# Kernel optimization log

Measured on AMD Instinct MI355X. Metric: run time of the kernel, lower is better.

The kernel has to match this reference:

```python
import jax
import jax.numpy as jnp
from jax import lax
import numpy as np

D_MODEL = 1024
BATCH = 8
SEQ = 4096
DEPTH = 4

GRID_W = 64
CTX_LEN = 256
EPS = 1e-6
N_BRANCH = 4
BRANCH_W = D_MODEL // 2

CONV_W = BRANCH_W
CONV_K = 3
LRU_W = BRANCH_W
LRU_HEADS = 8
LRU_HD = LRU_W // LRU_HEADS
LRU_CONV_K = 4
LRU_C = 8.0
CMLP_W = BRANCH_W
CMLP_GROUPS = 4
CMLP_GD = CMLP_W // CMLP_GROUPS
CHUNK = 128
MLA_HEADS = 8
QK_NOPE = 64
QK_ROPE = 32
V_HD = BRANCH_W // MLA_HEADS
Q_LORA = 384
KV_LORA = 256
MLA_SCALE = (QK_NOPE + QK_ROPE) ** -0.5
ROPE_THETA = 10000.0
Q_BLOCK = 128
D_FF = -(-8 * D_MODEL // (3 * 256)) * 256

SPLIT_SIZES = (LRU_W, KV_LORA, QK_ROPE, LRU_W, Q_LORA, CONV_W, CONV_W, CONV_W, CMLP_W, CMLP_W, N_BRANCH * D_MODEL)
IN_W = sum(SPLIT_SIZES)
CTX_STATE_COLS = LRU_W + KV_LORA + QK_ROPE


def rms_norm(x, g):
    x32 = x.astype(jnp.float32)
    y = x32 * lax.rsqrt(jnp.mean(x32 * x32, axis=-1, keepdims=True) + EPS)
    return (y * g.astype(jnp.float32)).astype(x.dtype)


def layer_norm(x, g, b):
    x32 = x.astype(jnp.float32)
    mu = jnp.mean(x32, axis=-1, keepdims=True)
    var = jnp.mean(jnp.square(x32 - mu), axis=-1, keepdims=True)
    y = (x32 - mu) * lax.rsqrt(var + EPS) * g.astype(jnp.float32) + b.astype(jnp.float32)
    return y.astype(x.dtype)


def modulate(h, shift, scale):
    return h * (1 + scale) + shift


def split_cols(z, sizes):
    idx = tuple(int(i) for i in np.cumsum(sizes)[:-1])
    return jnp.split(z, idx, axis=-1)


def dwconv(x, w, pad_left):
    k, ch = w.shape
    return lax.conv_general_dilated(
        x, w[:, None, :].astype(x.dtype), window_strides=(1,),
        padding=((pad_left, k - 1 - pad_left),),
        dimension_numbers=('NWC', 'WIO', 'NWC'), feature_group_count=ch)


def axial_rope_tables(row, col):
    n_freq = QK_ROPE // 4
    inv = ROPE_THETA ** (-jnp.arange(n_freq, dtype=jnp.float32) / n_freq)
    ang_r = row.astype(jnp.float32)[:, None] * inv
    ang_c = col.astype(jnp.float32)[:, None] * inv
    return jnp.cos(ang_r), jnp.sin(ang_r), jnp.cos(ang_c), jnp.sin(ang_c)


def _rotate(x, cos, sin):
    m = x.shape[-1] // 2
    x1, x2 = x[..., :m], x[..., m:]
    cos = cos.astype(x.dtype)
    sin = sin.astype(x.dtype)
    return jnp.concatenate([x1 * cos - x2 * sin, x1 * sin + x2 * cos], axis=-1)


def axial_rope(x, cos_r, sin_r, cos_c, sin_c):
    half = QK_ROPE // 2
    return jnp.concatenate([_rotate(x[..., :half], cos_r, sin_r), _rotate(x[..., half:], cos_c, sin_c)], axis=-1)


def short_conv_mixer(a_b, a_c, a_x, w_conv):
    return a_b * dwconv(a_c * a_x, w_conv, CONV_K // 2)


def rglru_coeffs(xc, w_a, b_a, w_x, b_x, lam):
    bn, n, _ = xc.shape
    x32 = xc.astype(jnp.float32)
    xh = x32.reshape(bn, n, LRU_HEADS, LRU_HD)
    r = jax.nn.sigmoid(jnp.einsum('blhi,hij->blhj', xh, w_a.astype(jnp.float32)).reshape(bn, n, LRU_W) + b_a.astype(jnp.float32))
    i = jax.nn.sigmoid(jnp.einsum('blhi,hij->blhj', xh, w_x.astype(jnp.float32)).reshape(bn, n, LRU_W) + b_x.astype(jnp.float32))
    log_a = -LRU_C * r * jax.nn.softplus(-lam.astype(jnp.float32))
    a = jnp.exp(log_a)
    b = jnp.sqrt(-jnp.expm1(2.0 * log_a)) * (i * x32)
    return a, b


def _scan_combine(left, right):
    a_l, b_l = left
    a_r, b_r = right
    return a_l * a_r, a_r * b_l + b_r


def linear_scan(a, b, h0, reverse):
    if h0 is not None:
        edge = -1 if reverse else 0
        b = b.at[:, edge].add(a[:, edge] * h0)
    return lax.associative_scan(_scan_combine, (a, b), reverse=reverse, axis=1)[1]


def rglru_bidirectional(x_lat, x_ctx, conv_w, conv_b, w_a, b_a, w_x, b_x, lam, need_ctx):
    xl = dwconv(x_lat, conv_w, LRU_CONV_K // 2) + conv_b
    xc = dwconv(x_ctx, conv_w, LRU_CONV_K // 2) + conv_b
    lat_sum = None
    ctx_sum = None
    for d, rev in enumerate((False, True)):
        a_c, b_c = rglru_coeffs(xc, w_a[d], b_a[d], w_x[d], b_x[d], lam[d])
        h_c = linear_scan(a_c, b_c, None, rev)
        h0 = h_c[:, 0] if rev else h_c[:, -1]
        a_l, b_l = rglru_coeffs(xl, w_a[d], b_a[d], w_x[d], b_x[d], lam[d])
        h_l = linear_scan(a_l, b_l, h0, rev)
        lat_sum = h_l if lat_sum is None else lat_sum + h_l
        if need_ctx:
            ctx_sum = h_c if ctx_sum is None else ctx_sum + h_c
    ctx_out = ctx_sum.astype(x_ctx.dtype) if need_ctx else None
    return lat_sum.astype(x_lat.dtype), ctx_out


def chunk_mlp_mixer(u_pre, v_pre, ln_g, ln_b, w_s, b_s):
    bn, n, _ = u_pre.shape
    u = jax.nn.gelu(u_pre)
    v = layer_norm(jax.nn.gelu(v_pre), ln_g, ln_b)
    vc = v.reshape(bn, n // CHUNK, CHUNK, CMLP_GROUPS, CMLP_GD)
    mixed = jnp.einsum('gpq,bnqgd->bnpgd', w_s, vc) + b_s.T[None, None, :, :, None]
    return u * mixed.reshape(bn, n, CMLP_W)


def mla_keys_values(kv_lat, k_rope, kv_norm_g, w_kv_up, rope):
    bn, n, _ = kv_lat.shape
    kv = (rms_norm(kv_lat, kv_norm_g) @ w_kv_up).reshape(bn, n, MLA_HEADS, QK_NOPE + V_HD)
    k_nope, v = kv[..., :QK_NOPE], kv[..., QK_NOPE:]
    if rope is not None:
        k_rope = axial_rope(k_rope, *rope)
    k_rope = jnp.broadcast_to(k_rope[:, :, None, :], (bn, n, MLA_HEADS, QK_ROPE))
    return jnp.concatenate([k_nope, k_rope], axis=-1), v


def mla_queries(q_lat, q_norm_g, w_q_up, rope):
    bn, n, _ = q_lat.shape
    q = (rms_norm(q_lat, q_norm_g) @ w_q_up).reshape(bn, n, MLA_HEADS, QK_NOPE + QK_ROPE)
    if rope is None:
        return q
    return jnp.concatenate([q[..., :QK_NOPE], axial_rope(q[..., QK_NOPE:], *rope)], axis=-1)


def softmax_attention(q, k, v):
    s = jnp.einsum('bqhd,bkhd->bhqk', q, k).astype(jnp.float32) * MLA_SCALE
    p = jax.nn.softmax(s, axis=-1).astype(v.dtype)
    return jnp.einsum('bhqk,bkhd->bqhd', p, v)


def latent_attention(q, k_all, v_all):
    bn, n, h, dk = q.shape
    qb = jnp.moveaxis(q.reshape(bn, n // Q_BLOCK, Q_BLOCK, h, dk), 1, 0)
    ob = lax.map(lambda qq: softmax_attention(qq, k_all, v_all), qb)
    return jnp.moveaxis(ob, 0, 1).reshape(bn, n, h * V_HD)


def merge_branches(ys, gate_pre, w_branch, w_out):
    d = w_out.shape[0]
    g = jax.nn.sigmoid(gate_pre)
    merged = g[..., :d] * (ys[0] @ w_branch[0])
    for n in range(1, N_BRANCH):
        merged = merged + g[..., n * d:(n + 1) * d] * (ys[n] @ w_branch[n])
    return merged @ w_out


def swiglu(h, w1, w3, w2):
    return (jax.nn.silu(h @ w1) * (h @ w3)) @ w2


def setup_inputs(seed: int = 0) -> dict:
    key = jax.random.key(seed)
    k = jax.random.split(key, 32)
    f32 = jnp.float32

    def nrm(i, shape, scale):
        return scale * jax.random.normal(k[i], shape, f32)

    L = DEPTH
    a_target = jax.random.uniform(k[16], (L, 2, LRU_W), f32, 0.9, 0.999)
    a_base = a_target ** (1.0 / LRU_C)
    lam = jnp.log(a_base) - jnp.log1p(-a_base)
    return {
        'x': nrm(0, (BATCH, SEQ, D_MODEL), 1.0),
        'c': nrm(1, (BATCH, D_MODEL), 1.0),
        'ctx': nrm(2, (BATCH, CTX_LEN, D_MODEL), 1.0),
        'c_ctx': nrm(3, (D_MODEL,), 1.0),
        'w_mod': nrm(4, (L, D_MODEL, 6 * D_MODEL), 0.5 * D_MODEL ** -0.5),
        'b_mod': nrm(5, (L, 6 * D_MODEL), 0.01),
        'norm1_g': 1.0 + nrm(6, (L, D_MODEL), 0.05),
        'norm2_g': 1.0 + nrm(7, (L, D_MODEL), 0.05),
        'w_in': nrm(8, (L, D_MODEL, IN_W), D_MODEL ** -0.5),
        'conv_a_w': nrm(9, (L, CONV_K, CONV_W), CONV_K ** -0.5),
        'lru_conv_w': nrm(10, (L, LRU_CONV_K, LRU_W), LRU_CONV_K ** -0.5),
        'lru_conv_b': nrm(11, (L, LRU_W), 0.01),
        'lru_w_a': nrm(12, (L, 2, LRU_HEADS, LRU_HD, LRU_HD), LRU_HD ** -0.5),
        'lru_b_a': nrm(13, (L, 2, LRU_W), 0.01),
        'lru_w_x': nrm(14, (L, 2, LRU_HEADS, LRU_HD, LRU_HD), LRU_HD ** -0.5),
        'lru_b_x': nrm(15, (L, 2, LRU_W), 0.01),
        'lru_lam': lam,
        'cmlp_ln_g': 1.0 + nrm(17, (L, CMLP_W), 0.05),
        'cmlp_ln_b': nrm(18, (L, CMLP_W), 0.01),
        'cmlp_w_s': nrm(19, (L, CMLP_GROUPS, CHUNK, CHUNK), CHUNK ** -0.5),
        'cmlp_b_s': 1.0 + nrm(20, (L, CMLP_GROUPS, CHUNK), 0.05),
        'mla_q_norm_g': 1.0 + nrm(21, (L, Q_LORA), 0.05),
        'mla_kv_norm_g': 1.0 + nrm(22, (L, KV_LORA), 0.05),
        'mla_w_q_up': nrm(23, (L, Q_LORA, MLA_HEADS * (QK_NOPE + QK_ROPE)), Q_LORA ** -0.5),
        'mla_w_kv_up': nrm(24, (L, KV_LORA, MLA_HEADS * (QK_NOPE + V_HD)), KV_LORA ** -0.5),
        'w_branch': nrm(25, (L, N_BRANCH, BRANCH_W, D_MODEL), BRANCH_W ** -0.5),
        'w_out': nrm(26, (L, D_MODEL, D_MODEL), D_MODEL ** -0.5),
        'w_ff1': nrm(27, (L, D_MODEL, D_FF), D_MODEL ** -0.5),
        'w_ff3': nrm(28, (L, D_MODEL, D_FF), D_MODEL ** -0.5),
        'w_ff2': nrm(29, (L, D_FF, D_MODEL), D_FF ** -0.5),
        'final_norm_g': 1.0 + nrm(30, (D_MODEL,), 0.05),
    }


def reference(x, c, ctx, c_ctx, w_mod, b_mod, norm1_g, norm2_g, w_in, conv_a_w,
              lru_conv_w, lru_conv_b, lru_w_a, lru_b_a, lru_w_x, lru_b_x, lru_lam,
              cmlp_ln_g, cmlp_ln_b, cmlp_w_s, cmlp_b_s, mla_q_norm_g, mla_kv_norm_g,
              mla_w_q_up, mla_w_kv_up, w_branch, w_out, w_ff1, w_ff3, w_ff2, final_norm_g):
    d = x.shape[-1]
    n_lat = x.shape[1]
    rows = n_lat // GRID_W
    row = jnp.repeat(jnp.arange(rows), GRID_W)
    col = jnp.tile(jnp.arange(GRID_W), rows)
    rope_k = axial_rope_tables(row, col)
    rope_q = tuple(t[:, None, :] for t in rope_k)
    s_lat = jax.nn.silu(c)
    s_ctx = jax.nn.silu(c_ctx)
    xc = ctx
    for l in range(DEPTH):
        last = l == DEPTH - 1
        sh1, sc1, g1, sh2, sc2, g2 = (m[:, None, :] for m in jnp.split(s_lat @ w_mod[l] + b_mod[l], 6, axis=-1))
        if last:
            sh1c, sc1c = jnp.split(s_ctx @ w_mod[l][:, :2 * d] + b_mod[l][:2 * d], 2, axis=-1)
# ... rest of the reference not shown
```

## Files before the change

### kernel.hip

```cpp
#include <hip/hip_runtime.h>
#include <hip/hip_bf16.h>
#include <hip/hip_cooperative_groups.h>
#include <cstdio>
#include <cstdint>
namespace cg = cooperative_groups;

typedef unsigned short u16;
using bf16x8 = __attribute__((ext_vector_type(8))) short;
using f32x4 = __attribute__((ext_vector_type(4))) float;

#define NB 8
#define SL 4096
#define SC 256
#define ST 4352
#define MTOT 34816
#define DM 1024
#define NTHR 512
#define EPS 1e-6f
#define LDS_BYTES 159744
#define DUP_ATTN 1
#define DUP_C1 1
#define DUP_C2 1
#define DUP_E 1
#define EXTRA_SYNC 0
#define GSYNC() do { xcd_barrier(xb); for (int q_ = 0; q_ < EXTRA_SYNC; ++q_) xcd_barrier(xb); } while (0)
#define DUP_LRU1 1
#define DUP_LRU3 1
#define DUP_PROJ 1

#define OFF_WINA 0
#define OFF_WINB (OFF_WINA + 2560 * 1024)
#define OFF_WGATE (OFF_WINB + 1792 * 1024)
#define OFF_WBR (OFF_WGATE + 4096 * 1024)
#define OFF_WOUT (OFF_WBR + 4 * 1024 * 512)
#define OFF_WFF13 (OFF_WOUT + 1024 * 1024)
#define OFF_WFF2 (OFF_WFF13 + 5632 * 1024)
#define OFF_WQUP (OFF_WFF2 + 1024 * 2816)
#define OFF_WKVUP (OFF_WQUP + 768 * 384)
#define OFF_WS (OFF_WKVUP + 1024 * 256)
#define OFF_WLRU (OFF_WS + 4 * 128 * 128)
#define W_ELEMS (OFF_WLRU + 2 * 8 * 4 * 32 * 64)

struct P {
  const float *x, *c, *ctx, *c_ctx, *w_mod, *b_mod, *norm1_g, *norm2_g, *w_in, *conv_a_w, *lru_conv_w, *lru_conv_b,
      *lru_w_a, *lru_b_a, *lru_w_x, *lru_b_x, *lru_lam, *cmlp_ln_g, *cmlp_ln_b, *cmlp_w_s, *cmlp_b_s, *q_norm_g,
      *kv_norm_g, *w_q_up, *w_kv_up, *w_branch, *w_out, *w_ff1, *w_ff3, *w_ff2, *final_g;
  float *out, *Xc, *mod, *rope;
  float2* summ;
  float* ssq;
  unsigned* bar;
  u16 *W, *H, *Ycat, *R1, *Q, *K, *Vt;
};

__device__ __forceinline__ uint32_t pack2(float a, float b) { uint32_t r; asm("v_cvt_pk_bf16_f32 %0, %1, %2" : "=v"(r) : "v"(a), "v"(b)); return r; }
__device__ __forceinline__ u16 f2bf(float f) { return (u16)(pack2(f, f) & 0xffffu); }
__device__ __forceinline__ float bf2f(u16 h) { return __uint_as_float(((uint32_t)h) << 16); }
__device__ __forceinline__ float sigmoidf_(float x) { return 1.f / (1.f + __expf(-x)); }
__device__ __forceinline__ float sigmoid_rcp_(float x) { return __builtin_amdgcn_rcpf(1.f + __expf(-x)); }
__device__ __forceinline__ float siluf_(float x) { return x * __builtin_amdgcn_rcpf(1.f + __expf(-x)); }
__device__ __forceinline__ float geluf_(float x) {
  float u = 0.7978845608028654f * (x + 0.044715f * x * x * x);
  return x * __builtin_amdgcn_rcpf(1.f + __expf(-2.f * u));
}
__device__ __forceinline__ void unpack8(const uint4& v, float* f) {
  f[0] = __uint_as_float(v.x << 16); f[1] = __uint_as_float(v.x & 0xffff0000u);
  f[2] = __uint_as_float(v.y << 16); f[3] = __uint_as_float(v.y & 0xffff0000u);
  f[4] = __uint_as_float(v.z << 16); f[5] = __uint_as_float(v.z & 0xffff0000u);
  f[6] = __uint_as_float(v.w << 16); f[7] = __uint_as_float(v.w & 0xffff0000u);
}
__device__ __forceinline__ uint4 pack8(const float* f) {
  uint4 v; v.x = pack2(f[0], f[1]); v.y = pack2(f[2], f[3]); v.z = pack2(f[4], f[5]); v.w = pack2(f[6], f[7]); return v;
}
template <int CTRL, int ROWMASK>
__device__ __forceinline__ float dpp0f(float src) {
  return __int_as_float(__builtin_amdgcn_update_dpp(0, __float_as_int(src), CTRL, ROWMASK, 0xf, false));
}
__device__ __forceinline__ float wave_sum(float v) {
  v += dpp0f<0x111, 0xf>(v); v += dpp0f<0x112, 0xf>(v); v += dpp0f<0x114, 0xf>(v); v += dpp0f<0x118, 0xf>(v);
  v += dpp0f<0x142, 0xa>(v); v += dpp0f<0x143, 0xc>(v);
  return __int_as_float(__builtin_amdgcn_readlane(__float_as_int(v), 63));
}
__device__ __forceinline__ float* xrow_ptr(const P& p, int r) {
  int b = r / ST, t = r - b * ST;
  return t < SL ? p.out + ((size_t)(b * SL + t)) * DM : p.Xc + ((size_t)(b * SC + t - SL)) * DM;
}
__device__ __forceinline__ int mod_idx(int r) { int b = r / ST, t = r - b * ST; return t < SL ? b : 8; }

template <int MT>
__device__ __forceinline__ void gemm_main(const u16* __restrict__ A, int lda, const u16* __restrict__ B, int ldb, int K,
                                          u16* lds, f32x4 (&acc)[MT][4]) {
  constexpr int BM = MT * 64;
  constexpr int ASZ = BM * 72, BSZ = 128 * 72, STG = ASZ + BSZ;
  int tid = threadIdx.x; asm volatile("" : "+v"(tid));
  const int lane = tid & 63, wid = tid >> 6, wr = wid >> 1, wc = wid & 1, fr = lane & 15, fq = lane >> 4;
  uint4 ra[MT], rb[2];
  const int nk = K >> 6;
  const int crow = tid >> 3, ckc = (tid & 7) * 8;
#pragma unroll
  for (int i = 0; i < MT; ++i) ra[i] = *(const uint4*)(A + (size_t)(crow + i * 64) * lda + ckc);
#pragma unroll
  for (int i = 0; i < 2; ++i) rb[i] = *(const uint4*)(B + (size_t)(crow + i * 64) * ldb + ckc);
  {
    u16* sa = lds; u16* sb = lds + ASZ;
#pragma unroll
    for (int i = 0; i < MT; ++i) *(uint4*)(sa + (crow + i * 64) * 72 + ckc) = ra[i];
#pragma unroll
    for (int i = 0; i < 2; ++i) *(uint4*)(sb + (crow + i * 64) * 72 + ckc) = rb[i];
  }
  __syncthreads();
  for (int kt = 0; kt < nk; ++kt) {
    const bool more = (kt + 1 < nk);
    if (more) {
      const int k0 = (kt + 1) * 64 + ckc;
#pragma unroll
      for (int i = 0; i < MT; ++i) ra[i] = *(const uint4*)(A + (size_t)(crow + i * 64) * lda + k0);
#pragma unroll
      for (int i = 0; i < 2; ++i) rb[i] = *(const uint4*)(B + (size_t)(crow + i * 64) * ldb + k0);
    }
    const u16* sa = lds + (kt & 1) * STG;
    const u16* sb = sa + ASZ;
#pragma unroll
    for (int ks = 0; ks < 2; ++ks) {
      bf16x8 a[MT], b[4];
#pragma unroll
      for (int m = 0; m < MT; ++m) a[m] = *(const bf16x8*)(sa + (wr * MT * 16 + m * 16 + fr) * 72 + ks * 32 + fq * 8);
#pragma unroll
      for (int n = 0; n < 4; ++n) b[n] = *(const bf16x8*)(sb + (wc * 64 + n * 16 + fr) * 72 + ks * 32 + fq * 8);
#pragma unroll
      for (int m = 0; m < MT; ++m)
#pragma unroll
        for (int n = 0; n < 4; ++n) acc[m][n] = __builtin_amdgcn_mfma_f32_16x16x32_bf16(a[m], b[n], acc[m][n], 0, 0, 0);
    }
    if (more) {
      u16* wa = lds + ((kt + 1) & 1) * STG; u16* wb = wa + ASZ;
#pragma unroll
      for (int i = 0; i < MT; ++i) *(uint4*)(wa + (crow + i * 64) * 72 + ckc) = ra[i];
#pragma unroll
      for (int i = 0; i < 2; ++i) *(uint4*)(wb + (crow + i * 64) * 72 + ckc) = rb[i];
    }
    __syncthreads();
  }
}

template <int MT, class Pre, class Epi>
__device__ __forceinline__ void gemm_phase(const u16* A, int lda, const u16* B, int ldb, int K, int nct, u16* lds, Pre pre,
                                           Epi epi, int id0, int idstride, int idoff) {
  constexpr int BM = MT * 64;
  const int nrt = MTOT / BM, ntile = nrt * nct;
  int first = id0;
  if (first < idoff) { int kk = (idoff - first + idstride - 1) / idstride; first += kk * idstride; }
  for (int gid = first; gid < idoff + ntile; gid += idstride) {
    int id = gid - idoff;
    int g = id / (8 * nct), rem = id - g * 8 * nct;
    int ct = rem >> 3, rt = g * 8 + (rem & 7);
    f32x4 acc[MT][4];
#pragma unroll
    for (int m = 0; m < MT; ++m)
#pragma unroll
      for (int n = 0; n < 4; ++n) acc[m][n] = (f32x4){0.f, 0.f, 0.f, 0.f};
    pre(rt * BM);
    gemm_main<MT>(A + (size_t)rt * BM * lda, lda, B + (size_t)ct * 128 * ldb, ldb, K, lds, acc);
    epi(rt * BM, ct * 128, acc);
    __syncthreads();
  }
}

#define LAS3 __attribute__((address_space(3)))
namespace g8 {
constexpr int BM = 256, BK = 64, HALF = 128, HTB = HALF * BK * 2, STAGE_BYTES = 8 * HTB, NXCD = 8, WGM = 8;
__device__ __forceinline__ int lds_byte(int r, int c) { const int st = (r >> 4) * 2 + (c >> 5), rr = r & 15, cc = c & 31, ob = rr * 64 + cc * 2; return st * 1024 + (ob ^ (((ob >> 9) & 1) << 5)); }
__device__ __forceinline__ void stage_rc(int b, int& R, int& C) { const int st = b / 1024, sb = b % 1024, swz = sb ^ (((sb >> 9) & 1) << 5); R = (st >> 1) * 16 + swz / 64; C = (st & 1) * 32 + (swz % 64) / 2; }
__device__ __forceinline__ int perm32(int rho) { const int n = rho >> 4, i = rho & 15; return 8 * (i >> 2) + 4 * n + (i & 3); }
struct Unit { const char* A; const char* B; int lda, K, pm, pn, aux; };
struct Order {
  int nM, nN, nwg, G, c;
  __device__ void init(int nM_, int nN_, int G_, int c_) { nM = nM_; nN = nN_; nwg = nM * nN; G = G_; c = c_; }
  __device__ bool tile(int i, int& pm, int& pn) const {
    const long L = (long)i * G + c; if (L >= nwg) return false;
    int wgid = (int)L; { const int q = nwg / NXCD, r = nwg % NXCD, xcd = wgid % NXCD, off = wgid / NXCD; wgid = (xcd < r ? xcd * (q + 1) : r * (q + 1) + (xcd - r) * q) + off; }
    const int nig = WGM * nN, gid = wgid / nig, fm = gid * WGM, gsz = (nM - fm) < WGM ? (nM - fm) : WGM;
    pm = fm + ((wgid % nig) % gsz); pn = (wgid % nig) / gsz;
    if (nM == 128) pm += pm >> 4;
    return true;
  }
};
struct Simple {
  Order o; const u16* A; const u16* Bt; int lda, K;
  __device__ bool next(int i, Unit& u) const {
    int pm, pn; if (!o.tile(i, pm, pn)) return false;
    u.A = (const char*)(A + (size_t)pm * 256 * lda); u.B = (const char*)(Bt + (size_t)pn * 256 * K); u.lda = lda; u.K = K; u.pm = pm; u.pn = pn; u.aux = 0; return true;
  }
};
__device__ __forceinline__ unsigned cvt_pk_bf16(float lo, float hi) { unsigned r; asm volatile("v_cvt_pk_bf16_f32 %0, %1, %2" : "=v"(r) : "v"(lo), "v"(hi)); return r; }

template <bool PERM, class Sched, class Epi>
__device__ __forceinline__ void gemm_phase(LAS3 unsigned char* lds, const Sched& S, const Epi& E) {
  int tid = threadIdx.x; asm volatile("" : "+v"(tid));
  const int wid = __builtin_amdgcn_readfirstlane(tid >> 6), lane = tid & 63, wr = wid >> 2, wc = wid & 3, fr = lane & 15, fq = lane >> 4;
  const size_t kstep = (size_t)(BK * 2);
#define G8_VOFF(LDA_, K_) do { int _t2 = tid; asm volatile("" : "+v"(_t2)); _Pragma("unroll") for (int _i = 0; _i < 2; ++_i) { int R, C; stage_rc(_t2 * 16 + _i * 8192, R, C); \
    const int Rb = PERM ? ((R & ~31) + perm32(R & 31)) : R; voffA[_i] = (unsigned)(R * (LDA_) + C) * 2u; voffB[_i] = (unsigned)(Rb * (K_) + C) * 2u; } \
    hstepA = (size_t)HALF * (LDA_) * 2; hstepB = (size_t)HALF * (K_) * 2; } while (0)
  const unsigned ldsw = (unsigned)wid * 1024u;
  const int aoff = lds_byte(wr * 64 + fr, fq * 8), boff = lds_byte(wc * 32 + fr, fq * 8);
#define G8_SA(b, h) (((b) * 2 + (h)) * HTB)
#define G8_SB(b, h) ((4 + (b) * 2 + (h)) * HTB)
#define G8_STAGE(bufoff, gbase, voff) do { _Pragma("unroll") for (int _i = 0; _i < 2; ++_i) \
    __builtin_amdgcn_global_load_lds((const unsigned*)((const char*)(gbase) + (voff)[_i]), (LAS3 unsigned*)(lds + (bufoff) + ldsw + _i * 8192), 16, 0, 0); } while (0)
#define G8_LDA(dst, b, h) do { _Pragma("unroll") for (int m = 0; m < 4; ++m) _Pragma("unroll") for (int k = 0; k < 2; ++k) dst[m][k] = *(const LAS3 bf16x8*)(lds + G8_SA(b, h) + aoff + m * 2048 + k * 1024); } while (0)
#define G8_LDB(dst, b, h) do { _Pragma("unroll") for (int n = 0; n < 2; ++n) _Pragma("unroll") for (int k = 0; k < 2; ++k) dst[n][k] = *(const LAS3 bf16x8*)(lds + G8_SB(b, h) + boff + n * 2048 + k * 1024); } while (0)
#define G8_MMA(ai, bj, At, Bt) do { __builtin_amdgcn_s_setprio(1); _Pragma("unroll") for (int m = 0; m < 4; ++m) _Pragma("unroll") for (int n = 0; n < 2; ++n) _Pragma("unroll") for (int k = 0; k < 2; ++k) \
    acc[ai][bj][m][n] = __builtin_amdgcn_mfma_f32_16x16x32_bf16(Bt[n][k], At[m][k], acc[ai][bj][m][n], 0, 0, 0); __builtin_amdgcn_s_setprio(0); } while (0)
#define G8_WAIT_V(n) asm volatile("s_waitcnt vmcnt(" #n ")" ::: "memory")
#define G8_WAIT_L(n) asm volatile("s_waitcnt lgkmcnt(" #n ")" ::: "memory")
#define G8_BAR __builtin_amdgcn_s_barrier()
#define G8_SCHED __builtin_amdgcn_sched_barrier(0)
  Unit cur, nxt; int ui = 0;
  if (!S.next(0, cur)) return;
  f32x4 acc[2][2][4][2];
#pragma unroll
  for (int a = 0; a < 2; ++a)
#pragma unroll
    for (int b = 0; b < 2; ++b)
#pragma unroll
      for (int m = 0; m < 4; ++m)
#pragma unroll
        for (int n = 0; n < 2; ++n) acc[a][b][m][n] = (f32x4){0.f, 0.f, 0.f, 0.f};
  bf16x8 At[4][2], B0[2][2], B1[2][2];
  const char* cA = cur.A; const char* cB = cur.B;
  unsigned voffA[2], voffB[2];
  size_t hstepA, hstepB;
  G8_VOFF(cur.lda, cur.K);
  G8_STAGE(G8_SB(0, 0), cB, voffB); G8_STAGE(G8_SA(0, 0), cA, voffA); G8_STAGE(G8_SB(0, 1), cB + hstepB, voffB); G8_STAGE(G8_SA(0, 1), cA + hstepA, voffA);
  if (wr == 1) G8_BAR;
  G8_WAIT_V(4); G8_BAR;
  G8_STAGE(G8_SB(1, 0), cB + kstep, voffB); G8_STAGE(G8_SA(1, 0), cA + kstep, voffA); G8_STAGE(G8_SB(1, 1), cB + hstepB + kstep, voffB);
  G8_WAIT_V(6); G8_BAR;
  for (;;) {
    const bool has_next = S.next(ui + 1, nxt);
    if (!has_next) nxt = cur;
    const char* nA = nxt.A; const char* nB = nxt.B;
    const int nt = cur.K / BK;
    for (int t = 0; t < nt; t += 2) {
      const bool last = (t == nt - 2);
      const char* a1 = cA + (size_t)(t + 1) * kstep;
      const char* a2 = last ? nA : cA + (size_t)(t + 2) * kstep; const char* b2 = last ? nB : cB + (size_t)(t + 2) * kstep;
      const char* a3 = a2 + kstep; const char* b3 = b2 + kstep;
      G8_LDB(B0, 0, 0); G8_SCHED; G8_LDA(At, 0, 0); G8_STAGE(G8_SA(1, 1), a1 + hstepA, voffA);
      G8_WAIT_L(8); G8_BAR; G8_WAIT_L(0); G8_MMA(0, 0, At, B0); G8_BAR; G8_SCHED;
      if (last) G8_VOFF(nxt.lda, nxt.K);
      G8_LDB(B1, 0, 1); G8_STAGE(G8_SB(0, 0), b2, voffB);
      G8_BAR; G8_WAIT_L(0); G8_MMA(0, 1, At, B1); G8_BAR;
      G8_LDA(At, 0, 1); G8_STAGE(G8_SA(0, 0), a2, voffA);
      G8_BAR; G8_WAIT_L(0); G8_MMA(1, 0, At, B0); G8_BAR; G8_SCHED;
      G8_STAGE(G8_SB(0, 1), b2 + hstepB, voffB);
      G8_WAIT_V(6); G8_BAR; G8_MMA(1, 1, At, B1); G8_BAR;
      G8_LDB(B0, 1, 0); G8_SCHED; G8_LDA(At, 1, 0); G8_STAGE(G8_SA(0, 1), a2 + hstepA, voffA);
      G8_WAIT_L(8); G8_BAR; G8_WAIT_L(0); G8_MMA(0, 0, At, B0); G8_BAR; G8_SCHED;
      G8_LDB(B1, 1, 1); G8_STAGE(G8_SB(1, 0), b3, voffB);
      G8_BAR; G8_WAIT_L(0); G8_MMA(0, 1, At, B1); G8_BAR;
      G8_LDA(At, 1, 1); G8_STAGE(G8_SA(1, 0), a3, voffA);
      G8_BAR; G8_WAIT_L(0); G8_MMA(1, 0, At, B0); G8_BAR; G8_SCHED;
      G8_STAGE(G8_SB(1, 1), b3 + hstepB, voffB);
      G8_WAIT_V(6); G8_BAR; G8_MMA(1, 1, At, B1); G8_BAR;
    }
    E(acc, cur, wr, wc, fr, fq, tid);
    if (!has_next) break;
#pragma unroll
    for (int a = 0; a < 2; ++a)
#pragma unroll
      for (int b = 0; b < 2; ++b)
#pragma unroll
        for (int m = 0; m < 4; ++m)
#pragma unroll
          for (int n = 0; n < 2; ++n) acc[a][b][m][n] = (f32x4){0.f, 0.f, 0.f, 0.f};
    cur = nxt; cA = nA; cB = nB; ++ui;
  }
  G8_WAIT_V(0);
  if (wr == 0) G8_BAR;
  G8_BAR;
#undef G8_VOFF
#undef G8_SA
#undef G8_SB
#undef G8_STAGE
#undef G8_LDA
#undef G8_LDB
#undef G8_MMA
#undef G8_WAIT_V
#undef G8_WAIT_L
#undef G8_BAR
#undef G8_SCHED
}
}

__device__ __forceinline__ void convT_job(const float* src0, const float* src1, int ldsrc, int kind, int off, int nvalid, u16* dst, int K,
                          int Ndst, const float* kscale, float mult, float* lds) {
  int tid = threadIdx.x; asm volatile("" : "+v"(tid));
  const int nkt = K >> 6, nitems = nkt * (Ndst >> 7);
  for (int it = blockIdx.x; it < nitems; it += gridDim.x) {
    const int kt = it % nkt, nt = it / nkt;
    float v[16];
#pragma unroll
    for (int e = 0; e < 16; ++e) {
      int idx = tid + e * 512, i = idx >> 7, j = idx & 127, n = nt * 128 + j, k = kt * 64 + i;
      if (kind == 0) {
        v[e] = (n < nvalid) ? src0[(size_t)k * ldsrc + off + n] : 0.f;
      } else {
        int g = n >> 8, w = n & 255;
        const float* sp = (w < 128) ? src0 : src1;
        v[e] = sp[(size_t)k * ldsrc + g * 128 + (w & 127)];
      }
    }
#pragma unroll
    for (int e = 0; e < 16; ++e) {
      int idx = tid + e * 512, i = idx >> 7, j = idx & 127, k = kt * 64 + i;
      float x = v[e];
      if (kscale) x *= kscale[k];
      lds[j * 65 + i] = x * mult;
    }
    __syncthreads();
// ... 705 lines not shown
#ifndef NO_CMLP
      if (it < 1088) cmlp_item(p, l, it, smem);
#endif
#ifndef NO_CONVA
      if (it >= 1088) conva_item(p, l, it - 1088);
#endif
    }
    GSYNC();

    {
      u16* Zb2 = p.R1;
      auto epi = [=](const f32x4(&acc)[2][2][4][2], const g8::Unit& u, int wr, int wc, int fr, int fq, int) {
#pragma unroll
        for (int ai = 0; ai < 2; ++ai)
#pragma unroll
          for (int m = 0; m < 4; ++m) {
            u16* rowp = Zb2 + (size_t)(u.pm * 256 + ai * 128 + wr * 64 + m * 16 + fr) * 1792 + u.pn * 256 + wc * 32 + 8 * fq;
#pragma unroll
            for (int bj = 0; bj < 2; ++bj) {
              uint4 w;
              w.x = g8::cvt_pk_bf16(acc[ai][bj][m][0][0], acc[ai][bj][m][0][1]); w.y = g8::cvt_pk_bf16(acc[ai][bj][m][0][2], acc[ai][bj][m][0][3]);
              w.z = g8::cvt_pk_bf16(acc[ai][bj][m][1][0], acc[ai][bj][m][1][1]); w.w = g8::cvt_pk_bf16(acc[ai][bj][m][1][2], acc[ai][bj][m][1][3]);
              *(uint4*)(rowp + bj * 128) = w;
            }
          }
        const int pn = u.pn;
        if (pn == 2 || pn == 5 || pn == 6) {
          const bool inc0 = (pn != 5) || (wc >= 1);
          const bool inc1 = (pn == 2) || (pn == 5) || (wc == 0);
          float* dst = p.ssq + (size_t)(u.pm * 256 + wr * 64 + fr) * 12 + (pn == 2 ? 0 : (pn == 5 ? 4 : 8)) + wc;
#pragma unroll
          for (int ai = 0; ai < 2; ++ai)
#pragma unroll
            for (int m = 0; m < 4; ++m) {
              float ss = 0.f;
#pragma unroll
              for (int n = 0; n < 2; ++n)
#pragma unroll
                for (int jj = 0; jj < 4; ++jj) {
                  const float v0 = acc[ai][0][m][n][jj], v1 = acc[ai][1][m][n][jj];
                  ss += (inc0 ? v0 * v0 : 0.f) + (inc1 ? v1 * v1 : 0.f);
                }
              ss += __shfl_xor(ss, 16);
              ss += __shfl_xor(ss, 32);
              if (fq == 0) dst[(ai * 128 + m * 16) * 12] = ss;
              asm volatile("" ::: "memory");
            }
        }
      };
      g8::Simple S; S.o.init(136, 7, nblk, bid); S.A = p.H; S.Bt = p.W + OFF_WINB; S.lda = 1024; S.K = 1024;
      g8::gemm_phase<true>(lds3, S, epi);
    }
    GSYNC();

    for (int rep = 0; rep < DUP_C2; ++rep)
    {
      const u16* Zb2 = p.R1;
      for (int r2 = 0; r2 < DUP_LRU1; ++r2) lru_run<1>(p, l, bid, nblk, smem);
      for (int r2 = 0; r2 < DUP_PROJ; ++r2) {
      {
        struct ProjSched {
          g8::Order o; const u16* Zb2; const u16* Wq; const u16* Wkv;
          __device__ bool next(int i, g8::Unit& u) const {
            int pm, pn; if (!o.tile(i, pm, pn)) return false;
            u.pm = pm; u.lda = 1792;
            if (pn < 3) { u.pn = pn; u.aux = 0; u.K = 384; u.A = (const char*)(Zb2 + (size_t)pm * 256 * 1792 + 1312); u.B = (const char*)(Wq + (size_t)pn * 256 * 384); }
            else { u.pn = pn - 3; u.aux = 1; u.K = 256; u.A = (const char*)(Zb2 + (size_t)pm * 256 * 1792 + 512); u.B = (const char*)(Wkv + (size_t)(pn - 3) * 256 * 256); }
            return true;
          }
        };
        ProjSched S; S.o.init(136, 7, nblk, bid); S.Zb2 = Zb2; S.Wq = p.W + OFF_WQUP; S.Wkv = p.W + OFF_WKVUP;
        auto epi = [=](const f32x4(&acc)[2][2][4][2], const g8::Unit& u, int wr, int wc, int fr, int fq, int) {
          const int row0 = u.pm * 256, b = row0 / ST, tb = row0 - b * ST;
          const int kv = u.aux;
          const float* sq = p.ssq + (size_t)row0 * 12;
          const float invn = kv ? (1.f / 256.f) : (1.f / 384.f);
#pragma unroll
          for (int ai = 0; ai < 2; ++ai)
#pragma unroll
            for (int m = 0; m < 4; ++m) {
              const int rl = ai * 128 + wr * 64 + m * 16 + fr;
              const float4 p0 = *(const float4*)(sq + rl * 12), p1 = *(const float4*)(sq + rl * 12 + 4), p2 = *(const float4*)(sq + rl * 12 + 8);
              const float ssum = kv ? ((p0.x + p0.y) + (p0.z + p0.w)) : (((p1.x + p1.y) + (p1.z + p1.w)) + ((p2.x + p2.y) + (p2.z + p2.w)));
              const float inv = rsqrtf(ssum * invn + EPS);
              const int t = tb + rl;
#pragma unroll
              for (int bj = 0; bj < 2; ++bj) {
                const int c8 = u.pn * 256 + bj * 128 + wc * 32 + 8 * fq;
                float v[8];
#pragma unroll
                for (int n = 0; n < 2; ++n)
#pragma unroll
                  for (int jj = 0; jj < 4; ++jj) v[n * 4 + jj] = acc[ai][bj][m][n][jj] * inv;
                if (!kv) {
                  const int head = c8 / 96, d = c8 - head * 96;
                  *(uint4*)(p.Q + ((size_t)(b * 8 + head) * ST + t) * 96 + d) = pack8(v);
                } else {
                  const int head = c8 >> 7, w = c8 & 127;
                  if (wc < 2) {
                    *(uint4*)(p.K + ((size_t)(b * 8 + head) * ST + t) * 96 + w) = pack8(v);
                  } else {
                    u16* vp = p.Vt + ((size_t)(b * 8 + head) * 64 + (w - 64)) * ST + t;
#pragma unroll
                    for (int e = 0; e < 8; ++e) vp[(size_t)e * ST] = f2bf(v[e]);
                  }
                }
              }
              asm volatile("" ::: "memory");
            }
        };
        g8::gemm_phase<true>(lds3, S, epi);
      }
      {
        const int off = 2176;
        int first = bid;
        if (first < off) { int kk = (off - first + nblk - 1) / nblk; first += kk * nblk; }
        for (int it = first; it < off + 136; it += nblk) krope_item(p, it - off);
      }
      }
    }
    GSYNC();

    for (int rep = 0; rep < DUP_ATTN; ++rep)
    {
      int it = bid;
      for (; it < 1088; it += nblk) attn_item(p, it, smem);
      for (int r2 = 0; r2 < DUP_LRU3; ++r2) lru_run<3>(p, l, it - 1088, nblk, smem);
    }
    GSYNC();

    {
      u16* Mg = p.R1;
      const int ntile = 272 * 8;
      int te = threadIdx.x; asm volatile("" : "+v"(te));
      const int lane_e = te & 63, wid_e = te >> 6;
      const int wr = wid_e >> 1, wc = wid_e & 1, fr = lane_e & 15, fq = lane_e >> 4;
      int estr = nblk; asm volatile("" : "+s"(estr));
      const int skipctx = (l == 3);
      for (int id = bid; id < ntile; id += estr) {
        int g = id >> 6, rem = id & 63;
        int ct = rem >> 3, rt = g * 8 + (rem & 7);
        if (skipctx && (rt % 34) >= 32) continue;
        f32x4 mg[2][4];
#pragma unroll
        for (int m = 0; m < 2; ++m)
#pragma unroll
          for (int n = 0; n < 4; ++n) mg[m][n] = (f32x4){0.f, 0.f, 0.f, 0.f};
        for (int nb = 0; nb < 4; ++nb) {
          f32x4 ag[2][4], ay[2][4];
#pragma unroll
          for (int m = 0; m < 2; ++m)
#pragma unroll
            for (int n = 0; n < 4; ++n) { ag[m][n] = (f32x4){0.f, 0.f, 0.f, 0.f}; ay[m][n] = (f32x4){0.f, 0.f, 0.f, 0.f}; }
          gemm_main<2>(p.H + (size_t)rt * 128 * 1024, 1024, p.W + OFF_WGATE + (size_t)(nb * 1024 + ct * 128) * 1024, 1024, 1024,
                       lds, ag);
          gemm_main<2>(p.Ycat + (size_t)rt * 128 * 2048 + nb * 512, 2048, p.W + OFF_WBR + (size_t)(nb * 1024 + ct * 128) * 512, 512,
                       512, lds, ay);
#pragma unroll
          for (int m = 0; m < 2; ++m)
#pragma unroll
            for (int n = 0; n < 4; ++n)
#pragma unroll
              for (int jj = 0; jj < 4; ++jj) mg[m][n][jj] += sigmoidf_(ag[m][n][jj]) * ay[m][n][jj];
        }
#pragma unroll
        for (int m = 0; m < 2; ++m) {
          u16* dst = Mg + (size_t)(rt * 128 + wr * 32 + m * 16 + fq * 4) * 1024 + ct * 128 + wc * 64 + fr;
#pragma unroll
          for (int n = 0; n < 4; ++n)
#pragma unroll
            for (int jj = 0; jj < 4; ++jj) dst[jj * 1024 + n * 16] = f2bf(mg[m][n][jj]);
          asm volatile("" ::: "memory");
        }
        __syncthreads();
      }
    }
    GSYNC();

    {
      auto epi = [=](const f32x4(&acc)[2][2][4][2], const g8::Unit& u, int wr, int wc, int fr, int fq, int) {
        float* xb = xrow_ptr(p, u.pm * 256);
        const float* gate = p.mod + ((size_t)l * 9 + mod_idx(u.pm * 256)) * 6144 + 2048 + u.pn * 256 + wc * 32 + 4 * fq;
        f32x4 gv[2][2];
#pragma unroll
        for (int bj = 0; bj < 2; ++bj)
#pragma unroll
          for (int n = 0; n < 2; ++n) gv[bj][n] = *(const f32x4*)(gate + bj * 128 + n * 16);
#pragma unroll
        for (int ai = 0; ai < 2; ++ai)
#pragma unroll
          for (int m = 0; m < 4; ++m) {
            float* rowp = xb + (size_t)(ai * 128 + wr * 64 + m * 16 + fr) * DM + u.pn * 256 + wc * 32 + 4 * fq;
#pragma unroll
            for (int bj = 0; bj < 2; ++bj)
#pragma unroll
              for (int n = 0; n < 2; ++n) {
                f32x4 xv = *(const f32x4*)(rowp + bj * 128 + n * 16);
                xv += gv[bj][n] * acc[ai][bj][m][n];
                *(f32x4*)(rowp + bj * 128 + n * 16) = xv;
              }
          }
      };
      g8::Simple S; S.o.init(l == 3 ? 128 : 136, 4, nblk, bid); S.A = p.R1; S.Bt = p.W + OFF_WOUT; S.lda = 1024; S.K = 1024;
      g8::gemm_phase<false>(lds3, S, epi);
    }
    GSYNC();

    norm_mod(p, l, p.norm2_g + l * 1024, 3072, 4096);
    GSYNC();

    {
      u16* U = p.R1;
      auto epi = [=](const f32x4(&acc)[2][2][4][2], const g8::Unit& u, int wr, int wc, int fr, int fq, int) {
#pragma unroll
        for (int ai = 0; ai < 2; ++ai)
#pragma unroll
          for (int m = 0; m < 4; ++m) {
            u16* rowp = U + (size_t)(u.pm * 256 + ai * 128 + wr * 64 + m * 16 + fr) * 2816 + u.pn * 128 + wc * 32 + 8 * fq;
            float v[8];
#pragma unroll
            for (int n = 0; n < 2; ++n)
#pragma unroll
              for (int jj = 0; jj < 4; ++jj) v[n * 4 + jj] = siluf_(acc[ai][0][m][n][jj]) * acc[ai][1][m][n][jj];
            uint4 w;
            w.x = g8::cvt_pk_bf16(v[0], v[1]); w.y = g8::cvt_pk_bf16(v[2], v[3]); w.z = g8::cvt_pk_bf16(v[4], v[5]); w.w = g8::cvt_pk_bf16(v[6], v[7]);
            *(uint4*)rowp = w;
          }
      };
      g8::Simple S; S.o.init(l == 3 ? 128 : 136, 22, nblk, bid); S.A = p.H; S.Bt = p.W + OFF_WFF13; S.lda = 1024; S.K = 1024;
      g8::gemm_phase<true>(lds3, S, epi);
    }
    GSYNC();

    {
      auto epi = [=](const f32x4(&acc)[2][2][4][2], const g8::Unit& u, int wr, int wc, int fr, int fq, int) {
        float* xb = xrow_ptr(p, u.pm * 256);
        const float* gate = p.mod + ((size_t)l * 9 + mod_idx(u.pm * 256)) * 6144 + 5120 + u.pn * 256 + wc * 32 + 4 * fq;
        f32x4 gv[2][2];
#pragma unroll
        for (int bj = 0; bj < 2; ++bj)
#pragma unroll
          for (int n = 0; n < 2; ++n) gv[bj][n] = *(const f32x4*)(gate + bj * 128 + n * 16);
#pragma unroll
        for (int ai = 0; ai < 2; ++ai)
#pragma unroll
          for (int m = 0; m < 4; ++m) {
            float* rowp = xb + (size_t)(ai * 128 + wr * 64 + m * 16 + fr) * DM + u.pn * 256 + wc * 32 + 4 * fq;
#pragma unroll
            for (int bj = 0; bj < 2; ++bj)
#pragma unroll
              for (int n = 0; n < 2; ++n) {
                f32x4 xv = *(const f32x4*)(rowp + bj * 128 + n * 16);
                xv += gv[bj][n] * acc[ai][bj][m][n];
                *(f32x4*)(rowp + bj * 128 + n * 16) = xv;
              }
          }
      };
      g8::Simple S; S.o.init(l == 3 ? 128 : 136, 4, nblk, bid); S.A = p.R1; S.Bt = p.W + OFF_WFF2; S.lda = 2816; S.K = 2816;
      g8::gemm_phase<false>(lds3, S, epi);
    }
    GSYNC();

  }

  const int lane = threadIdx.x & 63, wid = threadIdx.x >> 6;
  for (int r = bid * 8 + wid; r < NB * SL; r += nblk * 8) {
    float* xr = p.out + (size_t)r * DM;
    float4 v[4];
    float ss = 0.f;
#pragma unroll
    for (int i = 0; i < 4; ++i) {
      v[i] = *(const float4*)(xr + i * 256 + lane * 4);
      ss += v[i].x * v[i].x + v[i].y * v[i].y + v[i].z * v[i].z + v[i].w * v[i].w;
    }
    ss = wave_sum(ss);
    const float inv = rsqrtf(ss * (1.f / 1024.f) + EPS);
#pragma unroll
    for (int i = 0; i < 4; ++i) {
      float4 gg = *(const float4*)(p.final_g + i * 256 + lane * 4);
      float4 ov;
      ov.x = v[i].x * inv * gg.x; ov.y = v[i].y * inv * gg.y; ov.z = v[i].z * inv * gg.z; ov.w = v[i].w * inv * gg.w;
      *(float4*)(xr + i * 256 + lane * 4) = ov;
    }
  }
}

extern "C" void kernel_launch(void* const* d_in, const int* in_sizes, int n_in, void* d_out, int out_size, void* d_ws,
                              size_t ws_size, hipStream_t stream) {
  static int grid_blocks = 0;
  if (!grid_blocks) {
    int dev = 0, cus = 0, per_cu = 0;
    hipGetDevice(&dev);
    hipDeviceGetAttribute(&cus, hipDeviceAttributeMultiprocessorCount, dev);
    hipFuncSetAttribute((const void*)mega, hipFuncAttributeMaxDynamicSharedMemorySize, LDS_BYTES);
    hipOccupancyMaxActiveBlocksPerMultiprocessor(&per_cu, (const void*)mega, NTHR, LDS_BYTES);
    if (per_cu < 1) per_cu = 1;
    if (per_cu > 1) per_cu = 1;
    grid_blocks = cus * per_cu;
    (void)hipGetLastError();
  }
  P p{};
  const float** pf = (const float**)&p;
  for (int i = 0; i < 31; ++i) pf[i] = (const float*)d_in[i];
  p.out = (float*)d_out;
  size_t off = 0;
  auto take = [&](size_t bytes) { void* r = (char*)d_ws + off; off += (bytes + 255) & ~(size_t)255; return r; };
  p.Xc = (float*)take((size_t)NB * SC * DM * 4);
  p.mod = (float*)take((size_t)4 * 9 * 6144 * 4);
  p.rope = (float*)take((size_t)SL * 32 * 4);
  p.summ = (float2*)take((size_t)NB * 2 * 512 * 34 * 8);
// ... 16 lines not shown
```

Measured before the change: 12.90 ms.

## Use direct-to-LDS 128-wide K-tile GEMM mainloop in gated branch merge

Adds a GEMM mainloop for the gated branch-merge phase. It streams A and B tiles from global memory straight into LDS with global_load_lds, uses 128-wide K tiles, an XOR-swizzled LDS layout and double buffering, and raises wave priority around the MFMA issue. The aim is to drop the register round-trip and the vmem-to-ds store traffic of the old staged loader in this phase. The sigmoid also switches from a true division to the hardware reciprocal approximation, which is slightly less accurate. Costs include a larger LDS footprint per stage and a full vmcnt wait each iteration, which can limit how much load and compute overlap.

```diff
diff --git a/kernel.hip b/kernel.hip
--- a/kernel.hip
+++ b/kernel.hip
@@ -8,6 +8,7 @@
 typedef unsigned short u16;
 using bf16x8 = __attribute__((ext_vector_type(8))) short;
 using f32x4 = __attribute__((ext_vector_type(4))) float;
+#define LAS3 __attribute__((address_space(3)))
 
 #define NB 8
 #define SL 4096
@@ -55,7 +56,7 @@
 __device__ __forceinline__ uint32_t pack2(float a, float b) { uint32_t r; asm("v_cvt_pk_bf16_f32 %0, %1, %2" : "=v"(r) : "v"(a), "v"(b)); return r; }
 __device__ __forceinline__ u16 f2bf(float f) { return (u16)(pack2(f, f) & 0xffffu); }
 __device__ __forceinline__ float bf2f(u16 h) { return __uint_as_float(((uint32_t)h) << 16); }
-__device__ __forceinline__ float sigmoidf_(float x) { return 1.f / (1.f + __expf(-x)); }
+__device__ __forceinline__ float sigmoidf_(float x) { return __builtin_amdgcn_rcpf(1.f + __expf(-x)); }
 __device__ __forceinline__ float sigmoid_rcp_(float x) { return __builtin_amdgcn_rcpf(1.f + __expf(-x)); }
 __device__ __forceinline__ float siluf_(float x) { return x * __builtin_amdgcn_rcpf(1.f + __expf(-x)); }
 __device__ __forceinline__ float geluf_(float x) {
@@ -140,6 +141,41 @@
     }
     __syncthreads();
   }
+}
+
+__device__ __forceinline__ void gemm_main128(const u16* __restrict__ A, int lda, const u16* __restrict__ B, int ldb, int K,
+                                             LAS3 unsigned char* lds, f32x4 (&acc)[2][4]) {
+  constexpr int OPB = 128 * 256, STGB = 2 * OPB;
+  int tid = threadIdx.x; asm volatile("" : "+v"(tid));
+  const int lane = tid & 63, wid = __builtin_amdgcn_readfirstlane(tid >> 6), wr = wid >> 1, wc = wid & 1, fr = lane & 15, fq = lane >> 4;
+  const int drow = wid * 4 + (lane >> 4), dslot = lane & 15;
+  const int gch = (dslot ^ (drow & 15)) * 8;
+  const unsigned goffA = (unsigned)(drow * lda + gch), goffB = (unsigned)(drow * ldb + gch);
+  const unsigned rstepA = (unsigned)(32 * lda), rstepB = (unsigned)(32 * ldb);
+  const int nk = K >> 7;
+#define G128_DMA(st, kt) do { const int k0_ = (kt) * 128; \
+    _Pragma("unroll") for (int i_ = 0; i_ < 4; ++i_) { \
+      __builtin_amdgcn_global_load_lds((const unsigned*)(A + goffA + i_ * rstepA + k0_), (LAS3 unsigned*)(lds + (st) * STGB + (i_ * 8 + wid) * 1024), 16, 0, 0); \
+      __builtin_amdgcn_global_load_lds((const unsigned*)(B + goffB + i_ * rstepB + k0_), (LAS3 unsigned*)(lds + (st) * STGB + OPB + (i_ * 8 + wid) * 1024), 16, 0, 0); } } while (0)
+#define G128_MMA(st) do { LAS3 const unsigned char* sa = lds + (st) * STGB; LAS3 const unsigned char* sb = sa + OPB; \
+    _Pragma("unroll") for (int ks = 0; ks < 4; ++ks) { bf16x8 a[2], b[4]; \
+      _Pragma("unroll") for (int m = 0; m < 2; ++m) a[m] = *(LAS3 const bf16x8*)(sa + (wr * 32 + m * 16 + fr) * 256 + (((ks * 4 + fq) ^ fr) * 16)); \
+      _Pragma("unroll") for (int n = 0; n < 4; ++n) b[n] = *(LAS3 const bf16x8*)(sb + (wc * 64 + n * 16 + fr) * 256 + (((ks * 4 + fq) ^ fr) * 16)); \
+      __builtin_amdgcn_s_setprio(1); \
+      _Pragma("unroll") for (int m = 0; m < 2; ++m) _Pragma("unroll") for (int n = 0; n < 4; ++n) \
+        acc[m][n] = __builtin_amdgcn_mfma_f32_16x16x32_bf16(a[m], b[n], acc[m][n], 0, 0, 0); \
+      __builtin_amdgcn_s_setprio(0); } } while (0)
+  G128_DMA(0, 0);
+  asm volatile("s_waitcnt vmcnt(0)" ::: "memory");
+  __syncthreads();
+  for (int kt = 0; kt < nk; ++kt) {
+    if (kt + 1 < nk) G128_DMA((kt + 1) & 1, kt + 1);
+    G128_MMA(kt & 1);
+    asm volatile("s_waitcnt vmcnt(0)" ::: "memory");
+    __syncthreads();
+  }
+#undef G128_DMA
+#undef G128_MMA
 }
 
 template <int MT, class Pre, class Epi>
@@ -165,7 +201,6 @@
   }
 }
 
-#define LAS3 __attribute__((address_space(3)))
 namespace g8 {
 constexpr int BM = 256, BK = 64, HALF = 128, HTB = HALF * BK * 2, STAGE_BYTES = 8 * HTB, NXCD = 8, WGM = 8;
 __device__ __forceinline__ int lds_byte(int r, int c) { const int st = (r >> 4) * 2 + (c >> 5), rr = r & 15, cc = c & 31, ob = rr * 64 + cc * 2; return st * 1024 + (ob ^ (((ob >> 9) & 1) << 5)); }
@@ -1177,10 +1212,10 @@
           for (int m = 0; m < 2; ++m)
 #pragma unroll
             for (int n = 0; n < 4; ++n) { ag[m][n] = (f32x4){0.f, 0.f, 0.f, 0.f}; ay[m][n] = (f32x4){0.f, 0.f, 0.f, 0.f}; }
-          gemm_main<2>(p.H + (size_t)rt * 128 * 1024, 1024, p.W + OFF_WGATE + (size_t)(nb * 1024 + ct * 128) * 1024, 1024, 1024,
-                       lds, ag);
-          gemm_main<2>(p.Ycat + (size_t)rt * 128 * 2048 + nb * 512, 2048, p.W + OFF_WBR + (size_t)(nb * 1024 + ct * 128) * 512, 512,
-                       512, lds, ay);
+          gemm_main128(p.H + (size_t)rt * 128 * 1024, 1024, p.W + OFF_WGATE + (size_t)(nb * 1024 + ct * 128) * 1024, 1024, 1024,
+                       lds3, ag);
+          gemm_main128(p.Ycat + (size_t)rt * 128 * 2048 + nb * 512, 2048, p.W + OFF_WBR + (size_t)(nb * 1024 + ct * 128) * 512, 512,
+                       512, lds3, ay);
 #pragma unroll
           for (int m = 0; m < 2; ++m)
 #pragma unroll
```

New measurement: 11.50 ms. -10.8%, faster.
